# Performance work log

Hardware: AMD Instinct MI355X
Metric: run time of the kernel (lower is better)

Reference implementation:

```python
"""Hybrid interleaved decoder trunk: 4 layers, each = macaron half-step SwiGLU FFN,
one causal token mixer (layer i uses mixer i mod 3: A = multi-scale causal pooling,
B = chunkwise multi-scale retention, C = sliding-window GQA with attention sinks),
then a second half-step SwiGLU FFN. Every sub-layer is wrapped in sandwich RMSNorm.

Inputs:  x (BATCH, SEQ, D_MODEL) float32, positions (BATCH, SEQ) int32, weights.
Output:  (BATCH, SEQ, D_MODEL)
"""
import jax, jax.numpy as jnp
from jax import lax

D_MODEL = 2048
BATCH = 2
SEQ = 4096
DEPTH = 4

N_MIXERS = 3
EPS = 1e-6
D_FF = 5504
POOL_WINDOWS = (2, 4, 8, 16)
N_POOL_GROUPS = len(POOL_WINDOWS)
POOL_GROUP = D_MODEL // N_POOL_GROUPS
RET_HEADS = 8
RET_DK = D_MODEL // RET_HEADS
RET_DV = 2 * D_MODEL // RET_HEADS
RET_CHUNK = 128
SWA_HEADS = 32
SWA_KV_HEADS = 4
SWA_HD = 64
SWA_GROUP = SWA_HEADS // SWA_KV_HEADS
SWA_WINDOW = 128
SWA_BLOCK = 128
ROPE_THETA = 10000.0
N_POOL_LAYERS = (DEPTH + 2) // 3
N_RET_LAYERS = (DEPTH + 1) // 3
N_SWA_LAYERS = DEPTH // 3


def rms_norm(x, g):
    xf = x.astype(jnp.float32)
    y = xf * lax.rsqrt(jnp.mean(xf * xf, axis=-1, keepdims=True) + EPS)
    return (y * g.astype(jnp.float32)).astype(x.dtype)


def apply_rotary(x, positions, inv_freq):
    ang = positions.astype(jnp.float32)[:, :, None] * inv_freq[None, None, :]
    cos = jnp.cos(ang)[:, :, None, :]
    sin = jnp.sin(ang)[:, :, None, :]
    x1, x2 = jnp.split(x.astype(jnp.float32), 2, axis=-1)
    out = jnp.concatenate([x1 * cos - x2 * sin, x2 * cos + x1 * sin], axis=-1)
    return out.astype(x.dtype)


def swiglu(x, w_in, w_out):
    gate, up = jnp.split(x @ w_in, 2, axis=-1)
    return (jax.nn.silu(gate) * up) @ w_out


def pool_mixer(x, w_group, scale):
    """Causal multi-scale average pooling minus identity, per-group linear, channel scale."""
    B, S, D = x.shape
    xf = x.astype(jnp.float32).reshape(B, S, N_POOL_GROUPS, POOL_GROUP)
    cs = jnp.pad(jnp.cumsum(xf, axis=1), ((0, 0), (1, 0), (0, 0), (0, 0)))
    t = jnp.arange(1, S + 1)[:, None]
    win = jnp.array(POOL_WINDOWS)[None, :]
    lo = jnp.maximum(t - win, 0)
    cs_lo = cs[:, lo, jnp.arange(N_POOL_GROUPS)[None, :]]
    count = jnp.minimum(t, win).astype(jnp.float32)
    pooled = (cs[:, 1:] - cs_lo) / count[None, :, :, None]
    mixed = (pooled - xf).astype(x.dtype)
    y = jnp.einsum('bsgc,gcd->bsgd', mixed, w_group).reshape(B, S, D)
    return y * scale


def retention_mixer(x, positions, w_in, gn_g, gn_b, w_out):
    """Multi-scale retention (RetNet), chunkwise-recurrent form, swish-gated output."""
    B, S, D = x.shape
    N = S // RET_CHUNK
    hproj = x @ w_in
    q, k, v, g = jnp.split(hproj, [D, 2 * D, 4 * D], axis=-1)
    inv_freq = ROPE_THETA ** (-jnp.linspace(0.0, 1.0, RET_DK // 2, dtype=jnp.float32))
    q = apply_rotary(q.reshape(B, S, RET_HEADS, RET_DK), positions, inv_freq)
    k = apply_rotary(k.reshape(B, S, RET_HEADS, RET_DK), positions, inv_freq) * (RET_DK ** -0.5)
    v = v.reshape(B, S, RET_HEADS, RET_DV)

    def to_chunks(t):
        return t.astype(jnp.float32).reshape(B, N, RET_CHUNK, RET_HEADS, t.shape[-1]).transpose(1, 0, 3, 2, 4)

    log_gamma = jnp.log(1.0 - 2.0 ** (-5.0 - jnp.arange(RET_HEADS, dtype=jnp.float32)))
    idx = jnp.arange(RET_CHUNK, dtype=jnp.float32)
    rel = idx[:, None] - idx[None, :]
    inner_decay = jnp.where(rel[None] >= 0, jnp.exp(jnp.maximum(rel, 0.0)[None] * log_gamma[:, None, None]), 0.0)
    cross_decay = jnp.exp((idx + 1.0)[None, :] * log_gamma[:, None])
    state_decay = jnp.exp((RET_CHUNK - 1.0 - idx)[None, :] * log_gamma[:, None])
    chunk_decay = jnp.exp(RET_CHUNK * log_gamma)

    def step(state, qkv):
        qc, kc, vc = qkv
        scores = jnp.einsum('bhid,bhjd->bhij', qc, kc) * inner_decay[None]
        inner = jnp.einsum('bhij,bhjv->bhiv', scores, vc)
        cross = jnp.einsum('bhid,bhdv->bhiv', qc, state) * cross_decay[None, :, :, None]
        new_state = state * chunk_decay[None, :, None, None] + jnp.einsum(
            'bhjd,bhjv->bhdv', kc * state_decay[None, :, :, None], vc)
        return new_state, inner + cross

    state0 = jnp.zeros((B, RET_HEADS, RET_DK, RET_DV), jnp.float32)
    _, o = lax.scan(step, state0, (to_chunks(q), to_chunks(k), to_chunks(v)))
    o = o.transpose(1, 0, 3, 2, 4).reshape(B, S, RET_HEADS, RET_DV)
    mu = jnp.mean(o, axis=-1, keepdims=True)
    var = jnp.mean(jnp.square(o - mu), axis=-1, keepdims=True)
    o = (o - mu) * lax.rsqrt(var + EPS)
    o = o * gn_g.astype(jnp.float32).reshape(RET_HEADS, RET_DV) + gn_b.astype(jnp.float32).reshape(RET_HEADS, RET_DV)
    o = o.reshape(B, S, 2 * D).astype(x.dtype)
    return (jax.nn.silu(g) * o) @ w_out


def swa_mixer(x, positions, w_in, b_in, sinks, w_out, b_out):
    """Sliding-window (128) grouped-query attention with learned per-head sinks, banded blocks."""
    B, S, D = x.shape
    NB = S // SWA_BLOCK
    hproj = x @ w_in + b_in
    q, k, v = jnp.split(hproj, [SWA_HEADS * SWA_HD, (SWA_HEADS + SWA_KV_HEADS) * SWA_HD], axis=-1)
    inv_freq = ROPE_THETA ** (-jnp.arange(0, SWA_HD, 2, dtype=jnp.float32) / SWA_HD)
    q = apply_rotary(q.reshape(B, S, SWA_HEADS, SWA_HD), positions, inv_freq)
    k = apply_rotary(k.reshape(B, S, SWA_KV_HEADS, SWA_HD), positions, inv_freq)
    v = v.reshape(B, S, SWA_KV_HEADS, SWA_HD)

    qb = q.reshape(B, NB, SWA_BLOCK, SWA_KV_HEADS, SWA_GROUP, SWA_HD)

    def band(t):
        prev = jnp.pad(t, ((0, 0), (SWA_BLOCK, 0), (0, 0), (0, 0)))[:, :S]
        shp = (B, NB, SWA_BLOCK, SWA_KV_HEADS, SWA_HD)
        return jnp.concatenate([prev.reshape(shp), t.reshape(shp)], axis=2)

    kb, vb = band(k), band(v)
    i = jnp.arange(SWA_BLOCK)[:, None]
    j = jnp.arange(2 * SWA_BLOCK)[None, :]
    nblk = jnp.arange(NB)[:, None, None]
    diff = i + SWA_BLOCK - j
    key_pos = nblk * SWA_BLOCK - SWA_BLOCK + j
    allowed = (diff >= 0) & (diff < SWA_WINDOW) & (key_pos >= 0)

    scores = jnp.einsum('bnikgd,bnjkd->bnkgij', qb.astype(jnp.float32), kb.astype(jnp.float32)) * (SWA_HD ** -0.5)
    scores = jnp.where(allowed[None, :, None, None], scores, -jnp.inf)
    sink = jnp.broadcast_to(sinks.astype(jnp.float32).reshape(1, 1, SWA_KV_HEADS, SWA_GROUP, 1, 1),
                            scores.shape[:-1] + (1,))
    probs = jax.nn.softmax(jnp.concatenate([scores, sink], axis=-1), axis=-1)[..., :-1]
    out = jnp.einsum('bnkgij,bnjkd->bnikgd', probs, vb.astype(jnp.float32)).astype(x.dtype)
    out = out.reshape(B, S, SWA_HEADS * SWA_HD)
    return out @ w_out + b_out


def setup_inputs(seed: int = 0) -> dict:
    key = jax.random.key(seed)
    ks = jax.random.split(key, 24)
    f32 = jnp.float32

    def nrm(k, shape, fan_in):
        return jax.random.normal(k, shape, f32) * (fan_in ** -0.5)

    def gain(k, shape):
        return 1.0 + 0.05 * jax.random.normal(k, shape, f32)

    x = jax.random.normal(ks[0], (BATCH, SEQ, D_MODEL), f32)
    offsets = jax.random.randint(ks[1], (BATCH, 1), 0, 1024, dtype=jnp.int32)
    positions = offsets + jnp.arange(SEQ, dtype=jnp.int32)[None, :]
    swa_in = (SWA_HEADS + 2 * SWA_KV_HEADS) * SWA_HD
    return {
        "x": x,
        "positions": positions,
        "ln_ffn1": gain(ks[2], (DEPTH, 2, D_MODEL)),
        "ln_mix": gain(ks[3], (DEPTH, 2, D_MODEL)),
        "ln_ffn2": gain(ks[4], (DEPTH, 2, D_MODEL)),
        "ffn_w_in": nrm(ks[5], (DEPTH, 2, D_MODEL, 2 * D_FF), D_MODEL),
        "ffn_w_out": nrm(ks[6], (DEPTH, 2, D_FF, D_MODEL), D_FF),
        "pool_w": nrm(ks[7], (N_POOL_LAYERS, N_POOL_GROUPS, POOL_GROUP, POOL_GROUP), POOL_GROUP),
        "pool_scale": 1.0 + 0.1 * jax.random.normal(ks[8], (N_POOL_LAYERS, D_MODEL), f32),
        "ret_w_in": nrm(ks[9], (N_RET_LAYERS, D_MODEL, 6 * D_MODEL), D_MODEL),
        "ret_gn_g": gain(ks[10], (N_RET_LAYERS, 2 * D_MODEL)),
        "ret_gn_b": 0.02 * jax.random.normal(ks[11], (N_RET_LAYERS, 2 * D_MODEL), f32),
        "ret_w_out": nrm(ks[12], (N_RET_LAYERS, 2 * D_MODEL, D_MODEL), 2 * D_MODEL),
        "swa_w_in": nrm(ks[13], (N_SWA_LAYERS, D_MODEL, swa_in), D_MODEL),
        "swa_b_in": 0.02 * jax.random.normal(ks[14], (N_SWA_LAYERS, swa_in), f32),
        "swa_sinks": 0.5 * jax.random.normal(ks[15], (N_SWA_LAYERS, SWA_HEADS), f32),
        "swa_w_out": nrm(ks[16], (N_SWA_LAYERS, SWA_HEADS * SWA_HD, D_MODEL), SWA_HEADS * SWA_HD),
        "swa_b_out": 0.02 * jax.random.normal(ks[17], (N_SWA_LAYERS, D_MODEL), f32),
    }


def reference(x, positions, ln_ffn1, ln_mix, ln_ffn2, ffn_w_in, ffn_w_out,
              pool_w, pool_scale, ret_w_in, ret_gn_g, ret_gn_b, ret_w_out,
              swa_w_in, swa_b_in, swa_sinks, swa_w_out, swa_b_out):
    h = x
    for i in range(DEPTH):
        f = swiglu(rms_norm(h, ln_ffn1[i, 0]), ffn_w_in[i, 0], ffn_w_out[i, 0])
        h = h + 0.5 * rms_norm(f, ln_ffn1[i, 1])
        u = rms_norm(h, ln_mix[i, 0])
        kind, j = i % N_MIXERS, i // N_MIXERS
        if kind == 0:
            m = pool_mixer(u, pool_w[j], pool_scale[j])
        elif kind == 1:
            m = retention_mixer(u, positions, ret_w_in[j], ret_gn_g[j], ret_gn_b[j], ret_w_out[j])
        else:
            m = swa_mixer(u, positions, swa_w_in[j], swa_b_in[j], swa_sinks[j], swa_w_out[j], swa_b_out[j])
        h = h + rms_norm(m, ln_mix[i, 1])
        f = swiglu(rms_norm(h, ln_ffn2[i, 0]), ffn_w_in[i, 1], ffn_w_out[i, 1])
        h = h + 0.5 * rms_norm(f, ln_ffn2[i, 1])
    return h
```

## Files before the change

kernel.hip:

```cpp
#include <hip/hip_runtime.h>
#include <cstdio>
#include <cstdint>

#ifndef MK_MEGA
#define MK_MEGA 1
#endif

#define LAS __attribute__((address_space(3)))
#define GAS __attribute__((address_space(1)))
typedef unsigned short bf16_t;
typedef short bf16x8 __attribute__((ext_vector_type(8)));
typedef short bf16x4 __attribute__((ext_vector_type(4)));
typedef float f32x4 __attribute__((ext_vector_type(4)));
typedef float f32x2 __attribute__((ext_vector_type(2)));
typedef unsigned u32x4 __attribute__((ext_vector_type(4)));
typedef unsigned u32x2 __attribute__((ext_vector_type(2)));

constexpr int D = 2048, SEQ = 4096, NB = 2, M = NB * SEQ, DFF = 5504, DEPTH = 4;
constexpr float EPS = 1e-6f;
constexpr int RET_N = 6 * D;
constexpr int SWA_N = 2560;

__device__ __forceinline__ unsigned f2bf(float f) { unsigned u = __builtin_bit_cast(unsigned, f); return (u + 0x7fffu + ((u >> 16) & 1u)) >> 16; }
__device__ __forceinline__ unsigned pk2(float lo, float hi) { return f2bf(lo) | (f2bf(hi) << 16); }
__device__ __forceinline__ float bf2f(unsigned short b) { return __builtin_bit_cast(float, (unsigned)b << 16); }
__device__ __forceinline__ float bflo(unsigned w) { return __builtin_bit_cast(float, w << 16); }
__device__ __forceinline__ float bfhi(unsigned w) { return __builtin_bit_cast(float, w & 0xffff0000u); }
__device__ __forceinline__ float wave_sum(float v) {
#pragma unroll
    for (int o = 1; o < 64; o <<= 1) v += __shfl_xor(v, o);
    return v;
}
__device__ __forceinline__ float log2_gamma(int hd) { const float e = ldexpf(1.0f, -5 - hd); float p = 1.0f / 7.0f; p = p * e + 1.0f / 6.0f; p = p * e + 0.2f; p = p * e + 0.25f; p = p * e + 1.0f / 3.0f; p = p * e + 0.5f; p = p * e + 1.0f; return -1.44269504089f * e * p; }
__device__ __forceinline__ float fast_silu(float x) { return x * __builtin_amdgcn_rcpf(1.0f + __builtin_amdgcn_exp2f(-1.44269504089f * x)); }

namespace pg8 {
constexpr int BM = 256, BK = 64, HALF = 128, HTB = HALF * BK * 2, STAGE_BYTES = 8 * HTB, NXCD = 8, WGM = 8;
__host__ __device__ __forceinline__ int lds_byte(int r, int c) { const int st = (r >> 4) * 2 + (c >> 5), rr = r & 15, cc = c & 31, ob = rr * 64 + cc * 2; return st * 1024 + (ob ^ (((ob >> 9) & 1) << 5)); }
__host__ __device__ __forceinline__ void stage_rc(int b, int& R, int& C) { const int st = b / 1024, sb = b % 1024, swz = sb ^ (((sb >> 9) & 1) << 5); R = (st >> 1) * 16 + swz / 64; C = (st & 1) * 32 + (swz % 64) / 2; }
__host__ __device__ __forceinline__ int perm32(int rho) { const int n = rho >> 4, i = rho & 15; return 8 * (i >> 2) + 4 * n + (i & 3); }

struct Unit { int pm, pn, ka; };
struct Gemm { const bf16_t* A; const bf16_t* Bt; int M, N, K, lda, ldb; };

struct StaticOrder {
    int nM, nN, nwg, G, c, kgrp;
    __host__ __device__ void init(int M_, int N_, int G_, int c_, int kgrp_ = 0) { nM = M_ / BM; nN = N_ / BM; nwg = nM * nN; G = G_; c = c_; kgrp = kgrp_; }
    __host__ __device__ bool next(int i, Unit& u) const {
        const long L = (long)i * G + c; if (L >= nwg) return false;
        int wgid = (int)L; { const int q = nwg / NXCD, r = nwg % NXCD, xcd = wgid % NXCD, off = wgid / NXCD; wgid = (xcd < r ? xcd * (q + 1) : r * (q + 1) + (xcd - r) * q) + off; }
        const int nig = WGM * nN, gid = wgid / nig, fm = gid * WGM, gsz = (nM - fm) < WGM ? (nM - fm) : WGM;
        u.pm = fm + ((wgid % nig) % gsz); u.pn = (wgid % nig) / gsz; u.ka = kgrp ? (u.pn >> 1) * kgrp : 0; return true;
    }
    __device__ __forceinline__ void a_ready(const Unit&) const {}
    __device__ __forceinline__ void done(const Unit&) const {}
};

struct EpiF32 {
    static constexpr bool PERM = false;
    float* C; int ldc; const float* bias; const float* scale;
    __device__ __forceinline__ void operator()(const f32x4 (&acc)[2][2][4][2], const Unit& u, int wr, int wc, int fr, int fq) const {
        const int row0 = u.pm * BM + wr * 64 + fr, col0 = u.pn * BM + wc * 32 + 4 * fq;
        f32x4 bv[2][2], sv[2][2];
#pragma unroll
        for (int bj = 0; bj < 2; ++bj)
#pragma unroll
            for (int n = 0; n < 2; ++n) { bv[bj][n] = bias ? *(const f32x4*)(bias + col0 + bj * HALF + n * 16) : (f32x4){0.f, 0.f, 0.f, 0.f};
                                          sv[bj][n] = scale ? *(const f32x4*)(scale + col0 + bj * HALF + n * 16) : (f32x4){1.f, 1.f, 1.f, 1.f}; }
#pragma unroll
        for (int ai = 0; ai < 2; ++ai)
#pragma unroll
            for (int m = 0; m < 4; ++m) { float* rowp = C + (size_t)(row0 + ai * HALF + m * 16) * ldc + col0;
#pragma unroll
                for (int bj = 0; bj < 2; ++bj)
#pragma unroll
                    for (int n = 0; n < 2; ++n) *(f32x4*)(rowp + bj * HALF + n * 16) = (acc[ai][bj][m][n] + bv[bj][n]) * sv[bj][n]; }
    }
};
struct EpiSwiglu {
    static constexpr bool PERM = true;
    bf16_t* O; int ldc;
    __device__ __forceinline__ void operator()(const f32x4 (&acc)[2][2][4][2], const Unit& u, int wr, int wc, int fr, int fq) const {
        const int row0 = u.pm * BM + wr * 64 + fr, col0 = u.pn * HALF + wc * 32 + 8 * fq;
#pragma unroll
        for (int ai = 0; ai < 2; ++ai)
#pragma unroll
            for (int m = 0; m < 4; ++m) {
                const f32x4 g0 = acc[ai][0][m][0], g1 = acc[ai][0][m][1], u0 = acc[ai][1][m][0], u1 = acc[ai][1][m][1];
                u32x4 w;
// ... 157 lines not shown
constexpr size_t WS_U = 144 * MiB;
constexpr size_t WS_X2 = 176 * MiB;
constexpr size_t WS_BIG = 208 * MiB;
constexpr size_t WS_RO = 400 * MiB;
constexpr size_t WS_GT = 464 * MiB;
constexpr size_t WS_W = 528 * MiB;
constexpr size_t W_FFIN_SZ = (size_t)2 * DFF * D * 2, W_FFOUT_SZ = (size_t)D * DFF * 2;
constexpr size_t WS_WFFIN = WS_W, WS_WFFOUT = WS_WFFIN + 8 * W_FFIN_SZ, WS_WPOOL = WS_WFFOUT + 8 * W_FFOUT_SZ;
constexpr size_t WS_WRIN = WS_WPOOL + (size_t)2 * D * 512 * 2, WS_WROUT = WS_WRIN + (size_t)RET_N * D * 2, WS_WSIN = WS_WROUT + (size_t)D * 4096 * 2, WS_WSOUT = WS_WSIN + (size_t)SWA_N * D * 2;
constexpr size_t WS_END = WS_WSOUT + (size_t)D * D * 2;
constexpr int CW_BAR = 4096;

constexpr int RING_BYTES = 131072, MISC_OFF = RING_BYTES + 320, LDS_BYTES = 147456;

#define XB_TMO      128
#define XB_XCNT(j)  (256  + 64 * (j))
#define XB_XSUB(j)  (1280 + 64 * (j))
#define XB_XGEN(j)  (2304 + 64 * (j))
#define XB_TOP      3328
#define XB_TOPGEN   3392
#define XCD_BAR_WORDS 3456
#define XB_SPIN_CAP (1u << 18)
__device__ __forceinline__ unsigned xb_ld(unsigned* p)              { return __hip_atomic_load(p, __ATOMIC_RELAXED, __HIP_MEMORY_SCOPE_AGENT); }
__device__ __forceinline__ unsigned xb_add(unsigned* p, unsigned v) { return __hip_atomic_fetch_add(p, v, __ATOMIC_RELAXED, __HIP_MEMORY_SCOPE_AGENT); }
__device__ __forceinline__ unsigned xb_xcc_id() { return (unsigned)__builtin_amdgcn_s_getreg((3 << 11) | 20) & 0xFu; }
#define XB_SPIN(cond, bar) do { unsigned _sp = 0; while (cond) { __builtin_amdgcn_s_sleep(1); \
    if ((++_sp & 255u) == 0u) { if (xb_ld(&(bar)[XB_TMO])) break; if (_sp > XB_SPIN_CAP) { atomicAdd(&(bar)[XB_TMO], 1u); break; } } } } while (0)
struct XcdBarrier { unsigned* bar; unsigned x; volatile LAS unsigned* st; };
__device__ __forceinline__ XcdBarrier xcd_barrier_post(unsigned* bar, volatile LAS unsigned* st) {
    XcdBarrier b; b.bar = bar; b.x = xb_xcc_id(); b.st = st;
    if (threadIdx.x == 0) (void)xb_add(&bar[XB_XCNT(b.x)], 1u);
    return b;
}
__device__ __forceinline__ void xcd_barrier_complete(unsigned* bar, unsigned x, unsigned& nloc, unsigned& nx) {
    const unsigned G = gridDim.x * gridDim.y * gridDim.z;
    unsigned sum, cnt, mine, sp = 0u;
    for (;;) {
        sum = 0u; cnt = 0u; mine = 0u;
#pragma unroll
        for (unsigned j = 0; j < 16; ++j) { const unsigned c = xb_ld(&bar[XB_XCNT(j)]); sum += c; cnt += (c > 0u) ? 1u : 0u; mine = (j == x) ? c : mine; }
        if (sum == G) break;
        __builtin_amdgcn_s_sleep(1);
        if ((++sp & 255u) == 0u) { if (xb_ld(&bar[XB_TMO])) break; if (sp > XB_SPIN_CAP) { atomicAdd(&bar[XB_TMO], 1u); break; } }
    }
    nloc = mine > 0u ? mine : 1u; nx = cnt > 0u ? cnt : 1u;
}
__device__ __forceinline__ void xcd_barrier(const XcdBarrier& b) {
    asm volatile("s_waitcnt vmcnt(0)" ::: "memory");
    __syncthreads();
    if (threadIdx.x == 0) {
        unsigned* bar = b.bar;
        __builtin_amdgcn_s_waitcnt(0);
        unsigned nloc = b.st[0], nx = b.st[1];
        if (nloc == 0u) { xcd_barrier_complete(bar, b.x, nloc, nx); b.st[0] = nloc; b.st[1] = nx; }
        const unsigned old = xb_add(&bar[XB_XSUB(b.x)], 1u);
        const unsigned gen = old / nloc;
        if (old + 1u == (gen + 1u) * nloc) {
            __builtin_amdgcn_fence(__ATOMIC_RELEASE, "agent");
            asm volatile("s_waitcnt vmcnt(0)" ::: "memory");
            const unsigned og = xb_add(&bar[XB_TOP], 1u);
            const unsigned tg = og / nx;
            if (og + 1u == (tg + 1u) * nx) xb_add(&bar[XB_TOPGEN], 1u);
            else XB_SPIN(xb_ld(&bar[XB_TOPGEN]) == tg, bar);
            __builtin_amdgcn_fence(__ATOMIC_ACQUIRE, "agent");
            xb_add(&bar[XB_XGEN(b.x)], 1u);
            asm volatile("s_waitcnt vmcnt(0)" ::: "memory");
        } else {
            XB_SPIN(xb_ld(&bar[XB_XGEN(b.x)]) == gen, bar);
            __builtin_amdgcn_fence(__ATOMIC_ACQUIRE, "agent");
            asm volatile("s_waitcnt vmcnt(0)" ::: "memory");
        }
    }
    __syncthreads();
}

struct Frame {
    LAS unsigned char* lds;
    int tid, lane, wave, vcu, G;
};
#define LDS_WAIT() asm volatile("s_waitcnt lgkmcnt(0)" ::: "memory")
__device__ __forceinline__ Frame relaunder(const Frame& F0) { Frame F = F0; int t = threadIdx.x; asm volatile("" : "+v"(t)); F.tid = t; F.lane = t & 63; F.wave = __builtin_amdgcn_readfirstlane(t >> 6); return F; }

__device__ __forceinline__ void transpose_item(const float* W, int K, int N, bf16_t* WT, int k0, int n0, int drow0, LAS float* scr, int lane) {
#pragma unroll 8
    for (int i = 0; i < 32; ++i) { const int kk = 2 * i + (lane >> 5); scr[kk * 33 + (lane & 31)] = W[(size_t)(k0 + kk) * N + n0 + (lane & 31)]; }
    LDS_WAIT(); asm volatile("" ::: "memory");
    const int c = lane & 7;
#pragma unroll
    for (int j = 0; j < 4; ++j) { const int n = (lane >> 3) + 8 * j; const LAS float* s = scr + (8 * c) * 33 + n;
        u32x4 o; o.x = pk2(s[0 * 33], s[1 * 33]); o.y = pk2(s[2 * 33], s[3 * 33]); o.z = pk2(s[4 * 33], s[5 * 33]); o.w = pk2(s[6 * 33], s[7 * 33]);
        *(u32x4*)(WT + (size_t)(drow0 + n) * K + k0 + 8 * c) = o; }
    LDS_WAIT(); asm volatile("" ::: "memory");
}
__device__ __forceinline__ void convert_stack(const Frame& F0, const float* W, bf16_t* WT, int nmat, int K, int N, int mode) {
    const Frame F = relaunder(F0);
    LAS float* scr = (LAS float*)(F.lds + F.wave * 16384);
    const int gw = F.vcu * 8 + F.wave, NGW = F.G * 8;
    const int nblk = N / 32, per = (K / 64) * nblk, total = nmat * per;
    for (int it = gw; it < total; it += NGW) {
        const int mi = it / per, r = it - mi * per, kb = r / nblk, nb = r - kb * nblk, n0 = 32 * nb;
        int drow0 = n0;
        if (mode == 1) { const int hn = N / 2; drow0 = (n0 < hn) ? ((n0 >> 7) * 256 + (n0 & 127)) : (((n0 - hn) >> 7) * 256 + 128 + ((n0 - hn) & 127)); }
        else if (mode == 2) { const int t = n0 >> 8, w = n0 & 255; drow0 = t * 256 + ((w >> 5) & 1) * 128 + (w >> 6) * 32; }
        transpose_item(W + (size_t)mi * K * N, K, N, WT + (size_t)mi * K * N, 64 * kb, n0, drow0, scr, F.lane);
    }
}
__device__ __forceinline__ void sincos_dd(double ang, float& s, float& c) {
    const double q = rint(ang * 0.63661977236758134308);
    double r = fma(-q, 1.57079632679489655800e+00, ang); r = fma(-q, 6.12323399573676603587e-17, r);
    const int qi = (int)((long long)q & 3);
    const double r2 = r * r;
    double sp = -1.0 / 1307674368000.0; sp = fma(sp, r2, 1.0 / 6227020800.0); sp = fma(sp, r2, -1.0 / 39916800.0); sp = fma(sp, r2, 1.0 / 362880.0); sp = fma(sp, r2, -1.0 / 5040.0); sp = fma(sp, r2, 1.0 / 120.0); sp = fma(sp, r2, -1.0 / 6.0); sp = fma(sp * r2, r, r);
    double cp = 1.0 / 20922789888000.0; cp = fma(cp, r2, -1.0 / 87178291200.0); cp = fma(cp, r2, 1.0 / 479001600.0); cp = fma(cp, r2, -1.0 / 3628800.0); cp = fma(cp, r2, 1.0 / 40320.0); cp = fma(cp, r2, -1.0 / 720.0); cp = fma(cp, r2, 1.0 / 24.0); cp = fma(cp, r2, -0.5); cp = fma(cp, r2, 1.0);
    const double ss = (qi & 1) ? cp : sp, cc = (qi & 1) ? sp : cp;
    s = (float)((qi & 2) ? -ss : ss); c = (float)(((qi + 1) & 2) ? -cc : cc);
}
__device__ __forceinline__ void rope_tables(const Frame& F0, const int* pos, float* rc, float* rs, float* sc, float* ss) {
    const Frame F = relaunder(F0);
    const int gt = F.vcu * 512 + F.tid, NT = F.G * 512;
    for (int i = gt; i < M * 160; i += NT) {
        const int row = i / 160, j = i - row * 160;
        const double p = (double)pos[row];
        float s, c;
        if (j < 128) { const double invf = exp2(-(double)j * (13.287712379549449 / 127.0)); sincos_dd(p * invf, s, c); rc[(size_t)row * 128 + j] = c; rs[(size_t)row * 128 + j] = s; }
        else { const int jj = j - 128; const double invf = exp2(-(double)jj * (13.287712379549449 / 32.0)); sincos_dd(p * invf, s, c); sc[(size_t)row * 32 + jj] = c; ss[(size_t)row * 32 + jj] = s; }
    }
}

__device__ __forceinline__ void norm_phase(const Frame& F0, const float* hin, float* hout, const float* f, float alpha, const float* g1, const float* g2, bf16_t* u) {
    const Frame F = relaunder(F0);
    const int gw = F.vcu * 8 + F.wave, NGW = F.G * 8;
    for (int row = gw; row < M; row += NGW) {
        const f32x4* hr = (const f32x4*)(hin + (size_t)row * D) + F.lane;
        f32x4 hv[8];
#pragma unroll
        for (int j = 0; j < 8; ++j) hv[j] = hr[64 * j];
        if (f) {
            const f32x4* fr = (const f32x4*)(f + (size_t)row * D) + F.lane;
            f32x4 fv[8]; float ss = 0.f;
#pragma unroll
            for (int j = 0; j < 8; ++j) { fv[j] = fr[64 * j]; ss += (fv[j].x * fv[j].x + fv[j].y * fv[j].y) + (fv[j].z * fv[j].z + fv[j].w * fv[j].w); }
            const float rstd = alpha / sqrtf(wave_sum(ss) * (1.0f / D) + EPS);
#pragma unroll
            for (int j = 0; j < 8; ++j) { const f32x4 gv = ((const f32x4*)g1)[F.lane + 64 * j]; hv[j] = hv[j] + fv[j] * gv * rstd; }
        }
        if (hout) { f32x4* ho = (f32x4*)(hout + (size_t)row * D) + F.lane;
#pragma unroll
            for (int j = 0; j < 8; ++j) ho[64 * j] = hv[j]; }
        if (g2) {
            float ss = 0.f;
#pragma unroll
            for (int j = 0; j < 8; ++j) ss += (hv[j].x * hv[j].x + hv[j].y * hv[j].y) + (hv[j].z * hv[j].z + hv[j].w * hv[j].w);
            const float rstd = 1.0f / sqrtf(wave_sum(ss) * (1.0f / D) + EPS);
            u32x2* uo = (u32x2*)(u + (size_t)row * D) + F.lane;
#pragma unroll
            for (int j = 0; j < 8; ++j) { const f32x4 gv = ((const f32x4*)g2)[F.lane + 64 * j]; const f32x4 y = hv[j] * gv * rstd; u32x2 w; w.x = pk2(y.x, y.y); w.y = pk2(y.z, y.w); uo[64 * j] = w; }
        }
    }
}

__device__ __forceinline__ void pool_phase(const Frame& F0, const bf16_t* u, bf16_t* mixed) {
    const Frame F = relaunder(F0);
    const int gt = F.vcu * 512 + F.tid, NT = F.G * 512;
    for (int i = gt; i < M * (D / 8); i += NT) {
        const int row = i >> 8, c8 = i & 255, s = row & (SEQ - 1), w = 2 << (c8 >> 6);
        const int cnt = (s + 1 < w) ? (s + 1) : w;
        float a[8];
#pragma unroll
        for (int e = 0; e < 8; ++e) a[e] = 0.f;
        u32x4 self = (u32x4){0u, 0u, 0u, 0u};
        for (int k = 0; k < cnt; ++k) { const u32x4 v = *(const u32x4*)(u + (size_t)(row - k) * D + c8 * 8); if (k == 0) self = v;
            a[0] += bflo(v.x); a[1] += bfhi(v.x); a[2] += bflo(v.y); a[3] += bfhi(v.y); a[4] += bflo(v.z); a[5] += bfhi(v.z); a[6] += bflo(v.w); a[7] += bfhi(v.w); }
        const float inv = 1.0f / (float)cnt;
        u32x4 o;
        o.x = pk2(a[0] * inv - bflo(self.x), a[1] * inv - bfhi(self.x)); o.y = pk2(a[2] * inv - bflo(self.y), a[3] * inv - bfhi(self.y));
        o.z = pk2(a[4] * inv - bflo(self.z), a[5] * inv - bfhi(self.z)); o.w = pk2(a[6] * inv - bflo(self.w), a[7] * inv - bfhi(self.w));
        *(u32x4*)(mixed + (size_t)row * D + c8 * 8) = o;
    }
}

__device__ __forceinline__ void ds_tr4(unsigned a0, unsigned a1, unsigned a2, unsigned a3, bf16x8& f0, bf16x8& f1) {
    bf16x4 r0, r1, r2, r3;
    asm volatile("ds_read_b64_tr_b16 %0, %4\n\tds_read_b64_tr_b16 %1, %5\n\tds_read_b64_tr_b16 %2, %6\n\tds_read_b64_tr_b16 %3, %7\n\ts_waitcnt lgkmcnt(0)"
                 : "=&v"(r0), "=&v"(r1), "=&v"(r2), "=&v"(r3) : "v"(a0), "v"(a1), "v"(a2), "v"(a3) : "memory");
    f0 = __builtin_shufflevector(r0, r1, 0, 1, 2, 3, 4, 5, 6, 7); f1 = __builtin_shufflevector(r2, r3, 0, 1, 2, 3, 4, 5, 6, 7);
}
__device__ __forceinline__ bf16x8 pack8(const f32x4& a, const f32x4& b) {
// ... 122 lines not shown
static_assert(SA_END <= RING_BYTES, "swa LDS");
__device__ __forceinline__ void swa_attn_phase(const Frame& F0, const bf16_t* qkv, const float* sinks, bf16_t* ao) {
    const Frame F = relaunder(F0);
    const int w = F.wave, lane = F.lane, l15 = lane & 15, g = lane >> 4, q = (lane & 15) >> 2, p = lane & 3;
    const unsigned ldsb = (unsigned)(size_t)F.lds;
    for (int item = F.vcu; item < 256; item += F.G) {
        const int b = item >> 7, kvh = (item >> 5) & 3, nb = item & 31;
        const int hq = kvh * 8 + w;
        const float sink = sinks[hq];
        const int tok0 = b * SEQ + 128 * nb;
        __syncthreads();
#pragma unroll
        for (int i = 0; i < 4; ++i) { const int pc = F.tid + 512 * i, r = pc >> 3, c16 = pc & 7;
            unsigned z_ = 0u; asm volatile("" : "+v"(z_));
            u32x4 kv = (u32x4){z_, z_, z_, z_}, vv = kv;
            if (nb > 0 || r >= 128) { const bf16_t* src = qkv + (size_t)(tok0 - 128 + r) * SWA_N + 2048 + kvh * 64 + c16 * 8; kv = *(const u32x4*)src; vv = *(const u32x4*)(src + 256); }
            *(LAS u32x4*)(F.lds + SA_KB + r * SA_STR + c16 * 16) = kv; *(LAS u32x4*)(F.lds + SA_VB + r * SA_STR + c16 * 16) = vv; }
        if (F.tid < 128) { const int r = 256 + (F.tid >> 3), c16 = F.tid & 7; unsigned z_ = 0u; asm volatile("" : "+v"(z_)); *(LAS u32x4*)(F.lds + SA_VB + r * SA_STR + c16 * 16) = (u32x4){z_, z_, z_, z_}; }
        __syncthreads();
        for (int it = 0; it < 8; ++it) {
            const int row = tok0 + 16 * it + l15;
            bf16x8 qf[2];
#pragma unroll
            for (int ks = 0; ks < 2; ++ks) qf[ks] = __builtin_bit_cast(bf16x8, *(const u32x4*)(qkv + (size_t)row * SWA_N + hq * 64 + 32 * ks + 8 * g));
            f32x4 P[10];
            float mx = sink;
#pragma unroll
            for (int t = 0; t < 9; ++t) { const int jt = it + t; P[t] = (f32x4){0.f, 0.f, 0.f, 0.f};
#pragma unroll
                for (int ks = 0; ks < 2; ++ks) { const bf16x8 kf = *(const LAS bf16x8*)(F.lds + SA_KB + (16 * jt + l15) * SA_STR + (32 * ks + 8 * g) * 2);
                    P[t] = __builtin_amdgcn_mfma_f32_16x16x32_bf16(kf, qf[ks], P[t], 0, 0, 0); }
#pragma unroll
                for (int r = 0; r < 4; ++r) { const int jb = 16 * jt + 4 * g + r, diff = 16 * it + l15 + 128 - jb;
                    const bool ok = (diff >= 0) && (diff < 128) && (nb > 0 || jb >= 128);
                    const float sv = ok ? P[t][r] * 0.125f : -1e30f; P[t][r] = sv; mx = fmaxf(mx, sv); } }
            mx = fmaxf(mx, __shfl_xor(mx, 16)); mx = fmaxf(mx, __shfl_xor(mx, 32));
            float den = 0.f;
#pragma unroll
            for (int t = 0; t < 9; ++t)
#pragma unroll
                for (int r = 0; r < 4; ++r) { const float e = (P[t][r] > -1e29f) ? __builtin_amdgcn_exp2f((P[t][r] - mx) * 1.44269504089f) : 0.f; P[t][r] = e; den += e; }
            P[9] = (f32x4){0.f, 0.f, 0.f, 0.f};
            den += __shfl_xor(den, 16); den += __shfl_xor(den, 32);
            den += __builtin_amdgcn_exp2f((sink - mx) * 1.44269504089f);
            const float rden = 1.0f / den;
            f32x4 O[4];
#pragma unroll
            for (int dt = 0; dt < 4; ++dt) O[dt] = (f32x4){0.f, 0.f, 0.f, 0.f};
#pragma unroll
            for (int kk = 0; kk < 5; ++kk) {
                const bf16x8 pf = pack8(P[2 * kk], P[2 * kk + 1]);
                const unsigned va = ldsb + SA_VB + (16 * (it + 2 * kk) + 4 * g + q) * SA_STR + 4 * p * 2;
                bf16x8 v0, v1, v2, v3; ds_tr4(va, va + 16 * SA_STR, va + 32, va + 16 * SA_STR + 32, v0, v1); ds_tr4(va + 64, va + 16 * SA_STR + 64, va + 96, va + 16 * SA_STR + 96, v2, v3);
                O[0] = __builtin_amdgcn_mfma_f32_16x16x32_bf16(v0, pf, O[0], 0, 0, 0); O[1] = __builtin_amdgcn_mfma_f32_16x16x32_bf16(v1, pf, O[1], 0, 0, 0);
                O[2] = __builtin_amdgcn_mfma_f32_16x16x32_bf16(v2, pf, O[2], 0, 0, 0); O[3] = __builtin_amdgcn_mfma_f32_16x16x32_bf16(v3, pf, O[3], 0, 0, 0);
            }
            bf16_t* orow = ao + (size_t)row * D + hq * 64;
#pragma unroll
            for (int dt = 0; dt < 4; ++dt) { u32x2 wv; wv.x = pk2(O[dt][0] * rden, O[dt][1] * rden); wv.y = pk2(O[dt][2] * rden, O[dt][3] * rden); *(u32x2*)(orow + 16 * dt + 4 * g) = wv; }
        }
    }
}

constexpr int NPH = 61;
struct Args { const void* in[18]; float* out; unsigned char* ws; int ph_lo, ph_hi; };
typedef const Args __attribute__((address_space(4)))* KArgs;
__device__ __forceinline__ KArgs kargs() { KArgs p = (KArgs)__builtin_amdgcn_kernarg_segment_ptr(); asm volatile("" : "+s"(p)); return p; }
#define KIN(T, i) ((const T*)ka->in[i])
#define KWS(T, off) ((T*)(ka->ws + (off)))

__global__ void __launch_bounds__(512, 2) mk_fwd(Args args) {
    extern __shared__ __attribute__((aligned(16))) unsigned char lds_raw[];
    Frame F;
    F.lds = (LAS unsigned char*)lds_raw;
    F.tid = threadIdx.x; F.lane = F.tid & 63; F.wave = __builtin_amdgcn_readfirstlane(F.tid >> 6);
    F.G = gridDim.x; { const int bx = blockIdx.x; F.vcu = (F.G % 8 == 0) ? (bx % 8) * (F.G / 8) + bx / 8 : bx; }
    volatile LAS unsigned* MISC = (volatile LAS unsigned*)(F.lds + MISC_OFF);
    for (int u = F.tid; u < (LDS_BYTES - RING_BYTES) / 4; u += 512) ((LAS unsigned*)(F.lds + RING_BYTES))[u] = 0u;
    __syncthreads();
    const int lo = args.ph_lo, hi = args.ph_hi;
    XcdBarrier bar; bar.bar = (unsigned*)(args.ws + WS_CTL) + CW_BAR; bar.x = 0; bar.st = nullptr;
    if (hi - lo > 1) bar = xcd_barrier_post((unsigned*)(args.ws + WS_CTL) + CW_BAR, MISC + 8);
#define IN(k) (lo <= (k) && (k) < hi)
#define ENDP(k) do { if ((k) + 1 < hi) { XcdBarrier bb_ = bar; asm volatile("" : "+s"(bb_.bar)); xcd_barrier(bb_); } } while (0)

    if (IN(0)) {
        { KArgs ka = kargs(); convert_stack(F, KIN(float, 5), KWS(bf16_t, WS_WFFIN), 8, D, 2 * DFF, 1); }
        { KArgs ka = kargs(); convert_stack(F, KIN(float, 6), KWS(bf16_t, WS_WFFOUT), 8, DFF, D, 0); }
        { KArgs ka = kargs(); convert_stack(F, KIN(float, 7), KWS(bf16_t, WS_WPOOL), 8, 512, 512, 0); }
        { KArgs ka = kargs(); convert_stack(F, KIN(float, 9), KWS(bf16_t, WS_WRIN), 1, D, RET_N, 0); }
        { KArgs ka = kargs(); convert_stack(F, KIN(float, 12), KWS(bf16_t, WS_WROUT), 1, 2 * D, D, 0); }
        { KArgs ka = kargs(); convert_stack(F, KIN(float, 13), KWS(bf16_t, WS_WSIN), 1, D, SWA_N, 2); }
        { KArgs ka = kargs(); convert_stack(F, KIN(float, 16), KWS(bf16_t, WS_WSOUT), 1, D, D, 0); }
        { KArgs ka = kargs(); rope_tables(F, KIN(int, 1), KWS(float, WS_RCOS), KWS(float, WS_RSIN), KWS(float, WS_SCOS), KWS(float, WS_SSIN)); }
        { KArgs ka = kargs(); norm_phase(F, KIN(float, 0), nullptr, nullptr, 0.f, nullptr, KIN(float, 2), KWS(bf16_t, WS_U)); }
        ENDP(0);
    }

#pragma nounroll
    for (int L = 0; L < DEPTH; ++L) {
        const int pb = 1 + 16 * L, kind = L % 3;
#pragma nounroll
        for (int sub = 0; sub < 2; ++sub) {
            const int pf = pb + 9 * sub, wi = 2 * L + sub;
            if (IN(pf)) {
                KArgs ka = kargs();
                pg8::Gemm gm{KWS(bf16_t, WS_U), KWS(bf16_t, WS_WFFIN + (size_t)wi * W_FFIN_SZ), M, 2 * DFF, D, D, D};
                pg8::StaticOrder S; S.init(M, 2 * DFF, F.G, (int)blockIdx.x);
                pg8::EpiSwiglu E{KWS(bf16_t, WS_BIG), DFF};
                pg8::gemm_phase<pg8::EpiSwiglu, pg8::StaticOrder>(F.lds, gm, S, E);
                ENDP(pf);
            }
            if (IN(pf + 1)) {
                KArgs ka = kargs();
                pg8::Gemm gm{KWS(bf16_t, WS_BIG), KWS(bf16_t, WS_WFFOUT + (size_t)wi * W_FFOUT_SZ), M, D, DFF, DFF, DFF};
                pg8::StaticOrder S; S.init(M, D, F.G, (int)blockIdx.x);
                pg8::EpiF32 E{KWS(float, WS_F), D, nullptr, nullptr};
                pg8::gemm_phase<pg8::EpiF32, pg8::StaticOrder>(F.lds, gm, S, E);
                ENDP(pf + 1);
            }
            if (IN(pf + 2)) {
                KArgs ka = kargs();
                const float* gpost = (sub == 0 ? KIN(float, 2) : KIN(float, 4)) + (size_t)(L * 2 + 1) * D;
                const float* gnext = (sub == 0) ? KIN(float, 3) + (size_t)(L * 2) * D : (L + 1 < DEPTH ? KIN(float, 2) + (size_t)((L + 1) * 2) * D : nullptr);
                const float* hin = (L == 0 && sub == 0) ? KIN(float, 0) : KWS(float, WS_H);
                float* hout = (L + 1 == DEPTH && sub == 1) ? ka->out : KWS(float, WS_H);
                norm_phase(F, hin, hout, KWS(float, WS_F), 0.5f, gpost, gnext, KWS(bf16_t, WS_U));
                ENDP(pf + 2);
            }
            if (sub == 0) {
                const int pm = pb + 3;
                if (kind == 0) {
                    if (IN(pm)) { KArgs ka = kargs(); pool_phase(F, KWS(bf16_t, WS_U), KWS(bf16_t, WS_X2)); ENDP(pm); }
                } else if (kind == 1) {
                    if (IN(pm)) {
                        KArgs ka = kargs();
                        pg8::Gemm gm{KWS(bf16_t, WS_U), KWS(bf16_t, WS_WRIN), M, RET_N, D, D, D};
                        pg8::StaticOrder S; S.init(M, RET_N, F.G, (int)blockIdx.x);
                        pg8::EpiRetIn E{KWS(bf16_t, WS_BIG), KWS(float, WS_RCOS), KWS(float, WS_RSIN)};
                        pg8::gemm_phase<pg8::EpiRetIn, pg8::StaticOrder>(F.lds, gm, S, E);
                        ENDP(pm);
                    }
                    if (IN(pm + 1)) { KArgs ka = kargs(); ret_core_phase(F, KWS(bf16_t, WS_BIG), KWS(bf16_t, WS_RO)); ENDP(pm + 1); }
                    if (IN(pm + 2)) { KArgs ka = kargs(); ret_gate_phase(F, KWS(bf16_t, WS_RO), KWS(bf16_t, WS_BIG), KIN(float, 10), KIN(float, 11), KWS(bf16_t, WS_GT)); ENDP(pm + 2); }
                } else {
                    if (IN(pm)) {
                        KArgs ka = kargs();
                        pg8::Gemm gm{KWS(bf16_t, WS_U), KWS(bf16_t, WS_WSIN), M, SWA_N, D, D, D};
                        pg8::StaticOrder S; S.init(M, SWA_N, F.G, (int)blockIdx.x);
                        pg8::EpiSwaIn E{KWS(bf16_t, WS_BIG), KIN(float, 14), KWS(float, WS_SCOS), KWS(float, WS_SSIN)};
                        pg8::gemm_phase<pg8::EpiSwaIn, pg8::StaticOrder>(F.lds, gm, S, E);
                        ENDP(pm);
                    }
                    if (IN(pm + 1)) { KArgs ka = kargs(); swa_attn_phase(F, KWS(bf16_t, WS_BIG), KIN(float, 15), KWS(bf16_t, WS_X2)); ENDP(pm + 1); }
                }
                if (IN(pb + 7)) {
                    KArgs ka = kargs();
                    const int jm = L / 3;
                    pg8::Gemm gm; pg8::StaticOrder S; pg8::EpiF32 E{KWS(float, WS_F), D, nullptr, nullptr};
                    if (kind == 0) { gm = pg8::Gemm{KWS(bf16_t, WS_X2), KWS(bf16_t, WS_WPOOL + (size_t)jm * D * 512 * 2), M, D, 512, D, 512}; S.init(M, D, F.G, (int)blockIdx.x, 512); E.scale = KIN(float, 8) + (size_t)jm * D; }
                    else if (kind == 1) { gm = pg8::Gemm{KWS(bf16_t, WS_GT), KWS(bf16_t, WS_WROUT), M, D, 2 * D, 2 * D, 2 * D}; S.init(M, D, F.G, (int)blockIdx.x); }
                    else { gm = pg8::Gemm{KWS(bf16_t, WS_X2), KWS(bf16_t, WS_WSOUT), M, D, D, D, D}; S.init(M, D, F.G, (int)blockIdx.x); E.bias = KIN(float, 17); }
                    pg8::gemm_phase<pg8::EpiF32, pg8::StaticOrder>(F.lds, gm, S, E);
                    ENDP(pb + 7);
                }
                if (IN(pb + 8)) {
                    KArgs ka = kargs();
                    norm_phase(F, KWS(float, WS_H), KWS(float, WS_H), KWS(float, WS_F), 1.0f, KIN(float, 3) + (size_t)(L * 2 + 1) * D, KIN(float, 4) + (size_t)(L * 2) * D, KWS(bf16_t, WS_U));
                    ENDP(pb + 8);
                }
            }
        }
    }
#undef IN
#undef ENDP
}

static bool phase_exists(int p) {
    if (p == 0) return true;
    const int L = (p - 1) / 16, s = (p - 1) % 16, kind = L % 3;
    if (s <= 2 || (s >= 7 && s <= 11)) return true;
    if (s == 3) return true;
    if (s == 4) return kind != 0;
    if (s == 5) return kind == 1;
    return false;
}
extern "C" void kernel_launch(void* const* d_in, const int* in_sizes, int n_in, void* d_out, int out_size, void* d_ws, size_t ws_size, hipStream_t stream) {
    static int grid = 0;
    if (grid == 0) {
        if (n_in != 18 || in_sizes[0] != M * D || out_size != M * D || ws_size < WS_END) { fprintf(stderr, "kernel_launch: unexpected problem (n_in %d, in0 %d, out %d, ws %zu, need %zu)\n", n_in, n_in > 0 ? in_sizes[0] : -1, out_size, ws_size, (size_t)WS_END); grid = -1; return; }
        int dev = 0, cus = 0, per_cu = 0;
        if (hipGetDevice(&dev) != hipSuccess || hipDeviceGetAttribute(&cus, hipDeviceAttributeMultiprocessorCount, dev) != hipSuccess) { grid = -1; return; }
        if (hipFuncSetAttribute((const void*)mk_fwd, hipFuncAttributeMaxDynamicSharedMemorySize, LDS_BYTES) != hipSuccess) { fprintf(stderr, "kernel_launch: hipFuncSetAttribute failed\n"); grid = -1; return; }
        if (hipOccupancyMaxActiveBlocksPerMultiprocessor(&per_cu, (const void*)mk_fwd, 512, LDS_BYTES) != hipSuccess || per_cu < 1) fprintf(stderr, "kernel_launch: occupancy query says %d blocks per CU\n", per_cu);
        (void)hipGetLastError();
        grid = cus;
    }
    if (grid < 0) return;
    if (hipMemsetAsync((char*)d_ws + WS_CTL, 0, CTL_ZERO_BYTES, stream) != hipSuccess) return;
    Args a{};
    for (int i = 0; i < 18; ++i) a.in[i] = d_in[i];
    a.out = (float*)d_out; a.ws = (unsigned char*)d_ws;
#if MK_MEGA
    a.ph_lo = 0; a.ph_hi = NPH;
    hipLaunchKernelGGL(mk_fwd, dim3(grid), dim3(512), LDS_BYTES, stream, a);
#else
    for (int p = 0; p < NPH; ++p) { if (!phase_exists(p)) continue; a.ph_lo = p; a.ph_hi = p + 1; hipLaunchKernelGGL(mk_fwd, dim3(grid), dim3(512), LDS_BYTES, stream, a); }
#endif
}
```

Baseline: 5.887 ms.

## Defer later-layer weight conversion into FFN GEMM phases via atomic work queue

Phase 0 now converts only the first FFN weight pair (plus pooling weights) to bf16. Converting the remaining FFN matrices and the retention/SWA weights is spread across the first seven FFN-in GEMM phases. Blocks that finish their GEMM tiles early pull conversion items from a per-phase atomic counter queue, so conversion fills tail slack before each barrier instead of sitting on the critical path at the start. The transpose loads are also hoisted into registers with nontemporal loads. A DUP_KIND macro adds optional phase duplication for timing probes, which is off by default. The queue counters depend on control-workspace state being zeroed between launches.

```diff
diff --git a/kernel.hip b/kernel.hip
--- a/kernel.hip
+++ b/kernel.hip
@@ -5,6 +5,10 @@
 #ifndef MK_MEGA
 #define MK_MEGA 1
 #endif
+#ifndef DUP_KIND
+#define DUP_KIND 0
+#endif
+#define DUPN(k) ((DUP_KIND == (k)) ? 2 : 1)
 
 #define LAS __attribute__((address_space(3)))
 #define GAS __attribute__((address_space(1)))
@@ -328,8 +332,12 @@
 __device__ __forceinline__ Frame relaunder(const Frame& F0) { Frame F = F0; int t = threadIdx.x; asm volatile("" : "+v"(t)); F.tid = t; F.lane = t & 63; F.wave = __builtin_amdgcn_readfirstlane(t >> 6); return F; }
 
 __device__ __forceinline__ void transpose_item(const float* W, int K, int N, bf16_t* WT, int k0, int n0, int drow0, LAS float* scr, int lane) {
-#pragma unroll 8
-    for (int i = 0; i < 32; ++i) { const int kk = 2 * i + (lane >> 5); scr[kk * 33 + (lane & 31)] = W[(size_t)(k0 + kk) * N + n0 + (lane & 31)]; }
+    float wv[32];
+    { const float* wp = W + (size_t)(k0 + (lane >> 5)) * N + n0 + (lane & 31);
+#pragma unroll
+      for (int i = 0; i < 32; ++i) wv[i] = __builtin_nontemporal_load(wp + (size_t)(2 * i) * N); }
+#pragma unroll
+    for (int i = 0; i < 32; ++i) { const int kk = 2 * i + (lane >> 5); scr[kk * 33 + (lane & 31)] = wv[i]; }
     LDS_WAIT(); asm volatile("" ::: "memory");
     const int c = lane & 7;
 #pragma unroll
@@ -349,6 +357,44 @@
         if (mode == 1) { const int hn = N / 2; drow0 = (n0 < hn) ? ((n0 >> 7) * 256 + (n0 & 127)) : (((n0 - hn) >> 7) * 256 + 128 + ((n0 - hn) & 127)); }
         else if (mode == 2) { const int t = n0 >> 8, w = n0 & 255; drow0 = t * 256 + ((w >> 5) & 1) * 128 + (w >> 6) * 32; }
         transpose_item(W + (size_t)mi * K * N, K, N, WT + (size_t)mi * K * N, 64 * kb, n0, drow0, scr, F.lane);
+    }
+}
+__device__ __forceinline__ void conv_one(const float* W, bf16_t* WT, int K, int N, int mode, int r, LAS float* scr, int lane) {
+    const int nblk = N / 32, kb = r / nblk, nb = r - kb * nblk, n0 = 32 * nb;
+    int drow0 = n0;
+    if (mode == 1) { const int hn = N / 2; drow0 = (n0 < hn) ? ((n0 >> 7) * 256 + (n0 & 127)) : (((n0 - hn) >> 7) * 256 + 128 + ((n0 - hn) & 127)); }
+    else if (mode == 2) { const int t = n0 >> 8, w = n0 & 255; drow0 = t * 256 + ((w >> 5) & 1) * 128 + (w >> 6) * 32; }
+    transpose_item(W, K, N, WT, 64 * kb, n0, drow0, scr, lane);
+}
+constexpr int CW_QUEUE = 8192;
+constexpr int IT_FFIN = (D / 64) * (2 * DFF / 32), IT_FFOUT = (DFF / 64) * (D / 32), IT_RIN = (D / 64) * (RET_N / 32), IT_ROUT = (2 * D / 64) * (D / 32), IT_SIN = (D / 64) * (SWA_N / 32), IT_SOUT = (D / 64) * (D / 32);
+template <class KA> __device__ __forceinline__ void convert_tail(const Frame& F0, KA ka, int k) {
+    const Frame F = relaunder(F0);
+    unsigned char* ws = ka->ws;
+    LAS float* scr = (LAS float*)(F.lds + F.wave * 16384);
+    unsigned* head = (unsigned*)(ws + WS_CTL) + CW_QUEUE + 64 * k;
+    constexpr int RIN3 = IT_RIN / 3;
+    const int extra = (k == 0) ? (IT_ROUT + RIN3) : (k == 1) ? (IT_SIN + IT_SOUT + RIN3) : (k == 2) ? RIN3 : 0;
+    const int total = IT_FFIN + IT_FFOUT + extra;
+    constexpr int QB = 8;
+    for (;;) {
+        unsigned it0 = 0u;
+        if (F.lane == 0) it0 = __hip_atomic_fetch_add(head, (unsigned)QB, __ATOMIC_RELAXED, __HIP_MEMORY_SCOPE_AGENT);
+        it0 = (unsigned)__builtin_amdgcn_readfirstlane((int)it0);
+        if (it0 >= (unsigned)total) break;
+        for (int q = 0; q < QB; ++q) {
+            int r = (int)it0 + q; if (r >= total) break;
+            if (r < IT_FFIN) { conv_one((const float*)ka->in[5] + (size_t)(k + 1) * D * 2 * DFF, (bf16_t*)(ws + WS_WFFIN + (size_t)(k + 1) * W_FFIN_SZ), D, 2 * DFF, 1, r, scr, F.lane); continue; }
+            r -= IT_FFIN;
+            if (r < IT_FFOUT) { conv_one((const float*)ka->in[6] + (size_t)(k + 1) * DFF * D, (bf16_t*)(ws + WS_WFFOUT + (size_t)(k + 1) * W_FFOUT_SZ), DFF, D, 0, r, scr, F.lane); continue; }
+            r -= IT_FFOUT;
+            if (k == 0 && r < IT_ROUT) { conv_one((const float*)ka->in[12], (bf16_t*)(ws + WS_WROUT), 2 * D, D, 0, r, scr, F.lane); continue; }
+            if (k == 0) r -= IT_ROUT;
+            if (k == 1 && r < IT_SIN) { conv_one((const float*)ka->in[13], (bf16_t*)(ws + WS_WSIN), D, SWA_N, 2, r, scr, F.lane); continue; }
+            if (k == 1 && r < IT_SIN + IT_SOUT) { conv_one((const float*)ka->in[16], (bf16_t*)(ws + WS_WSOUT), D, D, 0, r - IT_SIN, scr, F.lane); continue; }
+            if (k == 1) r -= IT_SIN + IT_SOUT;
+            conv_one((const float*)ka->in[9], (bf16_t*)(ws + WS_WRIN), D, RET_N, 0, k * RIN3 + r, scr, F.lane);
+        }
     }
 }
 __device__ __forceinline__ void sincos_dd(double ang, float& s, float& c) {
@@ -637,18 +683,17 @@
     XcdBarrier bar; bar.bar = (unsigned*)(args.ws + WS_CTL) + CW_BAR; bar.x = 0; bar.st = nullptr;
     if (hi - lo > 1) bar = xcd_barrier_post((unsigned*)(args.ws + WS_CTL) + CW_BAR, MISC + 8);
 #define IN(k) (lo <= (k) && (k) < hi)
-#define ENDP(k) do { if ((k) + 1 < hi) { XcdBarrier bb_ = bar; asm volatile("" : "+s"(bb_.bar)); xcd_barrier(bb_); } } while (0)
+#define ENDP(k) do { if ((k) + 1 < hi) { _Pragma("nounroll") for (int rb_ = 0; rb_ < DUPN(7); ++rb_) { XcdBarrier bb_ = bar; asm volatile("" : "+s"(bb_.bar)); xcd_barrier(bb_); } } } while (0)
 
     if (IN(0)) {
-        { KArgs ka = kargs(); convert_stack(F, KIN(float, 5), KWS(bf16_t, WS_WFFIN), 8, D, 2 * DFF, 1); }
-        { KArgs ka = kargs(); convert_stack(F, KIN(float, 6), KWS(bf16_t, WS_WFFOUT), 8, DFF, D, 0); }
+#pragma nounroll
+      for (int rp_ = 0; rp_ < DUPN(1); ++rp_) {
+        { KArgs ka = kargs(); convert_stack(F, KIN(float, 5), KWS(bf16_t, WS_WFFIN), 1, D, 2 * DFF, 1); }
+        { KArgs ka = kargs(); convert_stack(F, KIN(float, 6), KWS(bf16_t, WS_WFFOUT), 1, DFF, D, 0); }
         { KArgs ka = kargs(); convert_stack(F, KIN(float, 7), KWS(bf16_t, WS_WPOOL), 8, 512, 512, 0); }
-        { KArgs ka = kargs(); convert_stack(F, KIN(float, 9), KWS(bf16_t, WS_WRIN), 1, D, RET_N, 0); }
-        { KArgs ka = kargs(); convert_stack(F, KIN(float, 12), KWS(bf16_t, WS_WROUT), 1, 2 * D, D, 0); }
-        { KArgs ka = kargs(); convert_stack(F, KIN(float, 13), KWS(bf16_t, WS_WSIN), 1, D, SWA_N, 2); }
-        { KArgs ka = kargs(); convert_stack(F, KIN(float, 16), KWS(bf16_t, WS_WSOUT), 1, D, D, 0); }
         { KArgs ka = kargs(); rope_tables(F, KIN(int, 1), KWS(float, WS_RCOS), KWS(float, WS_RSIN), KWS(float, WS_SCOS), KWS(float, WS_SSIN)); }
         { KArgs ka = kargs(); norm_phase(F, KIN(float, 0), nullptr, nullptr, 0.f, nullptr, KIN(float, 2), KWS(bf16_t, WS_U)); }
+      }
         ENDP(0);
     }
 
@@ -663,7 +708,9 @@
                 pg8::Gemm gm{KWS(bf16_t, WS_U), KWS(bf16_t, WS_WFFIN + (size_t)wi * W_FFIN_SZ), M, 2 * DFF, D, D, D};
                 pg8::StaticOrder S; S.init(M, 2 * DFF, F.G, (int)blockIdx.x);
                 pg8::EpiSwiglu E{KWS(bf16_t, WS_BIG), DFF};
+if (DUPN(2) == 2) { pg8::gemm_phase<pg8::EpiSwiglu, pg8::StaticOrder>(F.lds, gm, S, E); }
                 pg8::gemm_phase<pg8::EpiSwiglu, pg8::StaticOrder>(F.lds, gm, S, E);
+                if (wi < 7) { convert_tail(F, kargs(), wi); }
                 ENDP(pf);
             }
             if (IN(pf + 1)) {
@@ -671,6 +718,7 @@
                 pg8::Gemm gm{KWS(bf16_t, WS_BIG), KWS(bf16_t, WS_WFFOUT + (size_t)wi * W_FFOUT_SZ), M, D, DFF, DFF, DFF};
                 pg8::StaticOrder S; S.init(M, D, F.G, (int)blockIdx.x);
                 pg8::EpiF32 E{KWS(float, WS_F), D, nullptr, nullptr};
+if (DUPN(3) == 2) { pg8::gemm_phase<pg8::EpiF32, pg8::StaticOrder>(F.lds, gm, S, E); }
                 pg8::gemm_phase<pg8::EpiF32, pg8::StaticOrder>(F.lds, gm, S, E);
                 ENDP(pf + 1);
             }
@@ -680,34 +728,45 @@
                 const float* gnext = (sub == 0) ? KIN(float, 3) + (size_t)(L * 2) * D : (L + 1 < DEPTH ? KIN(float, 2) + (size_t)((L + 1) * 2) * D : nullptr);
                 const float* hin = (L == 0 && sub == 0) ? KIN(float, 0) : KWS(float, WS_H);
                 float* hout = (L + 1 == DEPTH && sub == 1) ? ka->out : KWS(float, WS_H);
+                if (DUPN(4) == 2) norm_phase(F, hin, KWS(float, WS_RO), KWS(float, WS_F), 0.5f, gpost, gnext, KWS(bf16_t, WS_GT));
                 norm_phase(F, hin, hout, KWS(float, WS_F), 0.5f, gpost, gnext, KWS(bf16_t, WS_U));
                 ENDP(pf + 2);
             }
             if (sub == 0) {
                 const int pm = pb + 3;
                 if (kind == 0) {
-                    if (IN(pm)) { KArgs ka = kargs(); pool_phase(F, KWS(bf16_t, WS_U), KWS(bf16_t, WS_X2)); ENDP(pm); }
+                    if (IN(pm)) { KArgs ka = kargs();
+if (DUPN(6) == 2) { pool_phase(F, KWS(bf16_t, WS_U), KWS(bf16_t, WS_X2)); }
+                pool_phase(F, KWS(bf16_t, WS_U), KWS(bf16_t, WS_X2)); ENDP(pm); }
                 } else if (kind == 1) {
                     if (IN(pm)) {
                         KArgs ka = kargs();
                         pg8::Gemm gm{KWS(bf16_t, WS_U), KWS(bf16_t, WS_WRIN), M, RET_N, D, D, D};
                         pg8::StaticOrder S; S.init(M, RET_N, F.G, (int)blockIdx.x);
                         pg8::EpiRetIn E{KWS(bf16_t, WS_BIG), KWS(float, WS_RCOS), KWS(float, WS_RSIN)};
-                        pg8::gemm_phase<pg8::EpiRetIn, pg8::StaticOrder>(F.lds, gm, S, E);
+if (DUPN(6) == 2) { pg8::gemm_phase<pg8::EpiRetIn, pg8::StaticOrder>(F.lds, gm, S, E); }
+                pg8::gemm_phase<pg8::EpiRetIn, pg8::StaticOrder>(F.lds, gm, S, E);
                         ENDP(pm);
                     }
-                    if (IN(pm + 1)) { KArgs ka = kargs(); ret_core_phase(F, KWS(bf16_t, WS_BIG), KWS(bf16_t, WS_RO)); ENDP(pm + 1); }
-                    if (IN(pm + 2)) { KArgs ka = kargs(); ret_gate_phase(F, KWS(bf16_t, WS_RO), KWS(bf16_t, WS_BIG), KIN(float, 10), KIN(float, 11), KWS(bf16_t, WS_GT)); ENDP(pm + 2); }
+                    if (IN(pm + 1)) { KArgs ka = kargs();
+if (DUPN(5) == 2) { ret_core_phase(F, KWS(bf16_t, WS_BIG), KWS(bf16_t, WS_RO)); }
+                ret_core_phase(F, KWS(bf16_t, WS_BIG), KWS(bf16_t, WS_RO)); ENDP(pm + 1); }
+                    if (IN(pm + 2)) { KArgs ka = kargs();
+if (DUPN(6) == 2) { ret_gate_phase(F, KWS(bf16_t, WS_RO), KWS(bf16_t, WS_BIG), KIN(float, 10), KIN(float, 11), KWS(bf16_t, WS_GT)); }
+                ret_gate_phase(F, KWS(bf16_t, WS_RO), KWS(bf16_t, WS_BIG), KIN(float, 10), KIN(float, 11), KWS(bf16_t, WS_GT)); ENDP(pm + 2); }
                 } else {
                     if (IN(pm)) {
                         KArgs ka = kargs();
                         pg8::Gemm gm{KWS(bf16_t, WS_U), KWS(bf16_t, WS_WSIN), M, SWA_N, D, D, D};
                         pg8::StaticOrder S; S.init(M, SWA_N, F.G, (int)blockIdx.x);
                         pg8::EpiSwaIn E{KWS(bf16_t, WS_BIG), KIN(float, 14), KWS(float, WS_SCOS), KWS(float, WS_SSIN)};
-                        pg8::gemm_phase<pg8::EpiSwaIn, pg8::StaticOrder>(F.lds, gm, S, E);
+if (DUPN(6) == 2) { pg8::gemm_phase<pg8::EpiSwaIn, pg8::StaticOrder>(F.lds, gm, S, E); }
+                pg8::gemm_phase<pg8::EpiSwaIn, pg8::StaticOrder>(F.lds, gm, S, E);
                         ENDP(pm);
                     }
-                    if (IN(pm + 1)) { KArgs ka = kargs(); swa_attn_phase(F, KWS(bf16_t, WS_BIG), KIN(float, 15), KWS(bf16_t, WS_X2)); ENDP(pm + 1); }
+                    if (IN(pm + 1)) { KArgs ka = kargs();
+if (DUPN(6) == 2) { swa_attn_phase(F, KWS(bf16_t, WS_BIG), KIN(float, 15), KWS(bf16_t, WS_X2)); }
+                swa_attn_phase(F, KWS(bf16_t, WS_BIG), KIN(float, 15), KWS(bf16_t, WS_X2)); ENDP(pm + 1); }
                 }
                 if (IN(pb + 7)) {
                     KArgs ka = kargs();
@@ -716,11 +775,13 @@
                     if (kind == 0) { gm = pg8::Gemm{KWS(bf16_t, WS_X2), KWS(bf16_t, WS_WPOOL + (size_t)jm * D * 512 * 2), M, D, 512, D, 512}; S.init(M, D, F.G, (int)blockIdx.x, 512); E.scale = KIN(float, 8) + (size_t)jm * D; }
                     else if (kind == 1) { gm = pg8::Gemm{KWS(bf16_t, WS_GT), KWS(bf16_t, WS_WROUT), M, D, 2 * D, 2 * D, 2 * D}; S.init(M, D, F.G, (int)blockIdx.x); }
                     else { gm = pg8::Gemm{KWS(bf16_t, WS_X2), KWS(bf16_t, WS_WSOUT), M, D, D, D, D}; S.init(M, D, F.G, (int)blockIdx.x); E.bias = KIN(float, 17); }
-                    pg8::gemm_phase<pg8::EpiF32, pg8::StaticOrder>(F.lds, gm, S, E);
+if (DUPN(6) == 2) { pg8::gemm_phase<pg8::EpiF32, pg8::StaticOrder>(F.lds, gm, S, E); }
+                pg8::gemm_phase<pg8::EpiF32, pg8::StaticOrder>(F.lds, gm, S, E);
                     ENDP(pb + 7);
                 }
                 if (IN(pb + 8)) {
                     KArgs ka = kargs();
+                    if (DUPN(4) == 2) norm_phase(F, KWS(float, WS_H), KWS(float, WS_RO), KWS(float, WS_F), 1.0f, KIN(float, 3) + (size_t)(L * 2 + 1) * D, KIN(float, 4) + (size_t)(L * 2) * D, KWS(bf16_t, WS_GT));
                     norm_phase(F, KWS(float, WS_H), KWS(float, WS_H), KWS(float, WS_F), 1.0f, KIN(float, 3) + (size_t)(L * 2 + 1) * D, KIN(float, 4) + (size_t)(L * 2) * D, KWS(bf16_t, WS_U));
                     ENDP(pb + 8);
                 }
```

New measurement: 5.717 ms. 2.9% less time.
